# Kernel optimization log

Measured on AMD Instinct MI355X. Metric: run time of the kernel, lower is better.

Reference implementation:

```python
"""Hybrid bidirectional encoder trunk: DEPTH layers, each with parallel head groups (Hymba-style).

Each layer:
  h = RMSNorm(x)
  one combined input projection h @ w_in -> columns split into
      mLSTM group : q,k (centred depthwise conv + SiLU), v, output gate o,
                    input/forget gate pre-activations for forward and backward scans
      NA group    : q,k,v for 2-D neighbourhood attention on the 64-wide token grid
  mLSTM group: bidirectional chunkwise-parallel mLSTM (exp input gate, sigmoid forget gate,
               running-max stabiliser), directions summed, headwise RMSNorm, sigmoid output gate
  NA group   : each token attends to its min(8,ROWS) x 16 clamped grid neighbourhood with a learned
               per-head 2-D relative position bias; keys/values gathered per query grid row
  x = x + concat(mLSTM_out, NA_out) @ w_out
  x = x + relu(RMSNorm(x) @ w_ff1)^2 @ w_ff2
Final RMSNorm.

Inputs: x (BATCH, SEQ, D_MODEL) float32 plus per-layer stacked parameters (leading DEPTH axis).
Output: (BATCH, SEQ, D_MODEL).
"""
import jax, jax.numpy as jnp
from jax import lax
import numpy as np

D_MODEL = 1024
BATCH = 8
SEQ = 4096
DEPTH = 2

GRID_W = 64
D_MIX = D_MODEL
D_MLSTM = D_MIX // 2
D_NA = D_MIX - D_MLSTM
MLSTM_HEADS = 4
MLSTM_HD = D_MLSTM // MLSTM_HEADS
NA_HEADS = 8
NA_HD = D_NA // NA_HEADS
CHUNK = 64
CONV_K = 3
NA_KH_MAX = 8
NA_KW = 16
D_FF = 4 * D_MODEL
N_GATES = 4 * MLSTM_HEADS
D_IN = 4 * D_MLSTM + N_GATES + 3 * D_NA
EPS = 1e-6


def rms_norm(x, w):
    xf = x.astype(jnp.float32)
    y = xf * lax.rsqrt(jnp.mean(xf * xf, axis=-1, keepdims=True) + EPS)
    return (y * w.astype(jnp.float32)).astype(x.dtype)


def centered_dwconv(x, w, b):
    c = x.shape[-1]
    y = lax.conv_general_dilated(
        x, w[:, None, :].astype(x.dtype), window_strides=(1,),
        padding=[(CONV_K // 2, CONV_K // 2)],
        dimension_numbers=("NWC", "WIO", "NWC"), feature_group_count=c)
    return y + b.astype(x.dtype)


def mlstm_chunkwise(q, k, v, i_pre, f_pre):
    """One-direction mLSTM. q,k,v (B,H,S,Dh) f32; i_pre,f_pre (B,H,S) f32 -> (B,H,S,Dh)."""
    bsz, nh, s, dh = q.shape
    nc = s // CHUNK
    q = q.reshape(bsz, nh, nc, CHUNK, dh)
    k = k.reshape(bsz, nh, nc, CHUNK, dh) * (dh ** -0.5)
    v = v.reshape(bsz, nh, nc, CHUNK, dh)
    logf = jax.nn.log_sigmoid(f_pre).reshape(bsz, nh, nc, CHUNK)
    ig = i_pre.reshape(bsz, nh, nc, CHUNK)
    b = jnp.cumsum(logf, axis=-1)
    total = b[..., -1]

    a = total[..., None] - b + ig
    m_loc = jnp.max(a, axis=-1)
    wa = jnp.exp(a - m_loc[..., None])
    c_loc = jnp.einsum("bhnlv,bhnlk->bhnvk", wa[..., None] * v, k)
    n_loc = jnp.einsum("bhnl,bhnlk->bhnk", wa, k)

    def step(carry, inp):
        c_st, n_st, m_st = carry
        tot, ml, cl, nl = inp
        m_new = jnp.maximum(tot + m_st, ml)
        s_old = jnp.exp(tot + m_st - m_new)
        s_loc = jnp.exp(ml - m_new)
        c_new = s_old[..., None, None] * c_st + s_loc[..., None, None] * cl
        n_new = s_old[..., None] * n_st + s_loc[..., None] * nl
        return (c_new, n_new, m_new), (c_st, n_st, m_st)

    init = (jnp.zeros((bsz, nh, dh, dh), jnp.float32),
            jnp.zeros((bsz, nh, dh), jnp.float32),
            jnp.zeros((bsz, nh), jnp.float32))
    xs = (jnp.moveaxis(total, 2, 0), jnp.moveaxis(m_loc, 2, 0),
          jnp.moveaxis(c_loc, 2, 0), jnp.moveaxis(n_loc, 2, 0))
    _, (c_prev, n_prev, m_prev) = lax.scan(step, init, xs)
    c_prev = jnp.moveaxis(c_prev, 0, 2)
    n_prev = jnp.moveaxis(n_prev, 0, 2)
    m_prev = jnp.moveaxis(m_prev, 0, 2)

    tri = jnp.tril(jnp.ones((CHUNK, CHUNK), dtype=bool))
    dmat = b[..., :, None] - b[..., None, :] + ig[..., None, :]
    dmat = jnp.where(tri, dmat, -jnp.inf)
    inter = b + m_prev[..., None]
    m = jnp.maximum(inter, jnp.max(dmat, axis=-1))
    w_inter = jnp.exp(inter - m)
    p = jnp.exp(dmat - m[..., None]) * jnp.einsum("bhnjd,bhnsd->bhnjs", q, k)
    num = (w_inter[..., None] * jnp.einsum("bhnvk,bhnjk->bhnjv", c_prev, q)
           + jnp.einsum("bhnjs,bhnsv->bhnjv", p, v))
    den = w_inter * jnp.einsum("bhnk,bhnjk->bhnj", n_prev, q) + jnp.sum(p, axis=-1)
    h = num / jnp.maximum(jnp.abs(den), jnp.exp(-m))[..., None]
    return h.reshape(bsz, nh, s, dh)


def mlstm_mixer(q, k, v, o_pre, gates, gate_b, norm_w):
    """Bidirectional mLSTM head group. q,k,v,o_pre (B,S,D_MLSTM); gates (B,S,N_GATES)."""
    bsz, s, _ = v.shape
    f32 = jnp.float32

    def heads(t):
        return t.astype(f32).reshape(bsz, s, MLSTM_HEADS, MLSTM_HD).transpose(0, 2, 1, 3)

    qh, kh, vh = heads(q), heads(k), heads(v)
    g = (gates.astype(f32) + gate_b.astype(f32)).reshape(bsz, s, 4, MLSTM_HEADS)
    g = g.transpose(2, 0, 3, 1)
    h_fwd = mlstm_chunkwise(qh, kh, vh, g[0], g[1])

    def flip(t):
        return jnp.flip(t, axis=2)

    h_bwd = flip(mlstm_chunkwise(flip(qh), flip(kh), flip(vh), flip(g[2]), flip(g[3])))
    h = h_fwd + h_bwd
    h = h * lax.rsqrt(jnp.mean(h * h, axis=-1, keepdims=True) + EPS)
    h = h.transpose(0, 2, 1, 3).reshape(bsz, s, D_MLSTM) * norm_w.astype(f32)
    return (jax.nn.sigmoid(o_pre.astype(f32)) * h).astype(v.dtype)


def neighbourhood_attention(q, k, v, rpb):
    """2-D neighbourhood attention on the (ROWS, GRID_W) grid. q,k,v (B,S,D_NA); rpb (H,2*KH_MAX-1,2*KW-1)."""
    bsz, s, _ = q.shape
    rows = s // GRID_W
    kh = min(NA_KH_MAX, rows)

    def grid(t):
        return t.reshape(bsz, rows, GRID_W, NA_HEADS, NA_HD)

    qg = grid(q) * (NA_HD ** -0.5)
    kg, vg = grid(k), grid(v)
    cols = np.arange(GRID_W)
    c_start = np.clip(cols - NA_KW // 2, 0, GRID_W - NA_KW)
    col_idx = c_start[:, None] + np.arange(NA_KW)[None, :]
    rel_c = col_idx - cols[:, None] + NA_KW - 1
    rpb_c = rpb[:, :, rel_c]

    def row_block(args):
        r, q_row = args
        rs = jnp.clip(r - kh // 2, 0, rows - kh)
        k_band = lax.dynamic_slice_in_dim(kg, rs, kh, axis=1)
        v_band = lax.dynamic_slice_in_dim(vg, rs, kh, axis=1)
        k_win = k_band[:, :, col_idx]
        v_win = v_band[:, :, col_idx]
        rel_r = rs + jnp.arange(kh) - r + NA_KH_MAX - 1
        bias = rpb_c[:, rel_r].transpose(0, 2, 1, 3)
        sc = jnp.einsum("bchd,brcwhd->bhcrw", q_row, k_win).astype(jnp.float32)
        sc = sc + bias[None].astype(jnp.float32)
        p = jax.nn.softmax(sc.reshape(bsz, NA_HEADS, GRID_W, kh * NA_KW), axis=-1)
        p = p.reshape(bsz, NA_HEADS, GRID_W, kh, NA_KW).astype(v.dtype)
        return jnp.einsum("bhcrw,brcwhd->bchd", p, v_win)

    out = lax.map(row_block, (jnp.arange(rows), jnp.moveaxis(qg, 1, 0)))
    return jnp.moveaxis(out, 0, 1).reshape(bsz, s, D_NA)


def setup_inputs(seed: int = 0) -> dict:
    key = jax.random.key(seed)
    ks = jax.random.split(key, 16)

    def nrm(k, shape, scale):
        return jax.random.normal(k, shape, jnp.float32) * scale

    x = nrm(ks[0], (BATCH, SEQ, D_MODEL), 1.0)
    norm1_w = 1.0 + nrm(ks[1], (DEPTH, D_MODEL), 0.02)
    w_in = nrm(ks[2], (DEPTH, D_MODEL, D_IN), D_MODEL ** -0.5)
    conv_w = nrm(ks[3], (DEPTH, CONV_K, 2 * D_MLSTM), CONV_K ** -0.5)
    conv_b = nrm(ks[4], (DEPTH, 2 * D_MLSTM), 0.02)
    f_bias = jnp.linspace(3.0, 6.0, MLSTM_HEADS, dtype=jnp.float32)
    i_bias = jnp.zeros((MLSTM_HEADS,), jnp.float32)
    base = jnp.concatenate([i_bias, f_bias, i_bias, f_bias])
    gate_b = base[None, :] + nrm(ks[5], (DEPTH, N_GATES), 0.1)
    mlstm_norm_w = 1.0 + nrm(ks[6], (DEPTH, D_MLSTM), 0.02)
    rpb = nrm(ks[7], (DEPTH, NA_HEADS, 2 * NA_KH_MAX - 1, 2 * NA_KW - 1), 0.1)
    w_out = nrm(ks[8], (DEPTH, D_MIX, D_MODEL), D_MIX ** -0.5)
    norm2_w = 1.0 + nrm(ks[9], (DEPTH, D_MODEL), 0.02)
    w_ff1 = nrm(ks[10], (DEPTH, D_MODEL, D_FF), D_MODEL ** -0.5)
    w_ff2 = nrm(ks[11], (DEPTH, D_FF, D_MODEL), D_FF ** -0.5)
    final_norm_w = 1.0 + nrm(ks[12], (D_MODEL,), 0.02)
    return {"x": x, "norm1_w": norm1_w, "w_in": w_in, "conv_w": conv_w, "conv_b": conv_b,
            "gate_b": gate_b, "mlstm_norm_w": mlstm_norm_w, "rpb": rpb, "w_out": w_out,
            "norm2_w": norm2_w, "w_ff1": w_ff1, "w_ff2": w_ff2, "final_norm_w": final_norm_w}


def reference(x, norm1_w, w_in, conv_w, conv_b, gate_b, mlstm_norm_w, rpb, w_out,
              norm2_w, w_ff1, w_ff2, final_norm_w):
    splits = np.cumsum([D_MLSTM, D_MLSTM, D_MLSTM, D_MLSTM, N_GATES, D_NA, D_NA]).tolist()
    for l in range(DEPTH):
        h = rms_norm(x, norm1_w[l])
        proj = h @ w_in[l]
        q_m, k_m, v_m, o_m, gates, q_n, k_n, v_n = jnp.split(proj, splits, axis=-1)
        qk = jax.nn.silu(centered_dwconv(jnp.concatenate([q_m, k_m], axis=-1), conv_w[l], conv_b[l]))
        q_m, k_m = qk[..., :D_MLSTM], qk[..., D_MLSTM:]
        y_m = mlstm_mixer(q_m, k_m, v_m, o_m, gates, gate_b[l], mlstm_norm_w[l])
        y_n = neighbourhood_attention(q_n, k_n, v_n, rpb[l])
        y = jnp.concatenate([y_m.astype(x.dtype), y_n.astype(x.dtype)], axis=-1)
        x = x + y @ w_out[l]
        h = rms_norm(x, norm2_w[l])
        x = x + jnp.square(jax.nn.relu(h @ w_ff1[l])) @ w_ff2[l]
    return rms_norm(x, final_norm_w)
```

## Files before the change

### kernel.hip

```cpp
#include <hip/hip_runtime.h>
#include <hip/hip_cooperative_groups.h>
#include <cstdio>
namespace cg = cooperative_groups;

#ifndef MULTI_LAUNCH
#define MULTI_LAUNCH 0
#endif
#ifndef PHASE_MASK
#define PHASE_MASK 0xffff
#endif
#define PH_ON(k) ((PHASE_MASK >> (k)) & 1)
#ifndef REPEAT_MASK
#define REPEAT_MASK 0
#endif
#define REP(k) ((REPEAT_MASK >> (k)) & 1)

#define LAS __attribute__((address_space(3)))
typedef unsigned short bf16_t;
typedef short bf16x8 __attribute__((ext_vector_type(8)));
typedef short s16x4 __attribute__((ext_vector_type(4)));
typedef float f32x4 __attribute__((ext_vector_type(4)));
typedef unsigned u32x4 __attribute__((ext_vector_type(4)));
typedef unsigned u32x2 __attribute__((ext_vector_type(2)));
typedef unsigned ssq_t;
// ... 239 lines not shown
    if (!S.next(0, cur)) return;
    f32x4 acc[2][2][4][2];
#pragma unroll
    for (int a = 0; a < 2; ++a)
#pragma unroll
        for (int b = 0; b < 2; ++b)
#pragma unroll
            for (int m = 0; m < 4; ++m)
#pragma unroll
                for (int n = 0; n < 2; ++n) acc[a][b][m][n] = (f32x4){0.f, 0.f, 0.f, 0.f};
    bf16x8 At[4][2], B0[2][2], B1[2][2];
    ssq_t pv[8] = {0u, 0u, 0u, 0u, 0u, 0u, 0u, 0u};
    const char* cA = (const char*)g.A + (size_t)cur.pm * tstepA; const char* cB = (const char*)g.Bt + (size_t)cur.pn * tstepB;
    PG8_STAGE(PG8_SB(0, 0), cB, voffB); PG8_STAGE(PG8_SA(0, 0), cA, voffA); PG8_STAGE(PG8_SB(0, 1), cB + hstepB, voffB); PG8_STAGE(PG8_SA(0, 1), cA + hstepA, voffA);
    if (wr == 1) PG8_BAR;
    PG8_WAIT_V(4); PG8_BAR;
    PG8_STAGE(PG8_SB(1, 0), cB + kstep, voffB); PG8_STAGE(PG8_SA(1, 0), cA + kstep, voffA); PG8_STAGE(PG8_SB(1, 1), cB + hstepB + kstep, voffB);
    PG8_WAIT_V(6); PG8_BAR;
    for (;;) {
        const bool has_next = S.next(ui + 1, nxt);
        const char* nA = has_next ? (const char*)g.A + (size_t)nxt.pm * tstepA : cA; const char* nB = has_next ? (const char*)g.Bt + (size_t)nxt.pn * tstepB : cB;
        for (int t = 0; t < nt; t += 2) {
            const bool last = (t == nt - 2);
            const char* a1 = cA + (size_t)(t + 1) * kstep;
            const char* a2 = last ? nA : cA + (size_t)(t + 2) * kstep; const char* b2 = last ? nB : cB + (size_t)(t + 2) * kstep;
            const char* a3 = a2 + kstep; const char* b3 = b2 + kstep;
            if (Epi::HAS_PRE && last) E.pre(cur, wr, fr, pv);
            PG8_LDB(B0, 0, 0); PG8_SCHED; PG8_LDA(At, 0, 0); PG8_STAGE(PG8_SA(1, 1), a1 + hstepA, voffA);
            PG8_WAIT_L(8); PG8_BAR; PG8_WAIT_L(0); PG8_MMA(0, 0, At, B0); PG8_BAR; PG8_SCHED;
            PG8_LDB(B1, 0, 1); PG8_STAGE(PG8_SB(0, 0), b2, voffB);
            PG8_BAR; PG8_WAIT_L(0); PG8_MMA(0, 1, At, B1); PG8_BAR;
            PG8_LDA(At, 0, 1); PG8_STAGE(PG8_SA(0, 0), a2, voffA);
            PG8_BAR; PG8_WAIT_L(0); PG8_MMA(1, 0, At, B0); PG8_BAR; PG8_SCHED;
            PG8_STAGE(PG8_SB(0, 1), b2 + hstepB, voffB);
            PG8_WAIT_V(6); PG8_BAR; PG8_MMA(1, 1, At, B1); PG8_BAR;
            PG8_LDB(B0, 1, 0); PG8_SCHED; PG8_LDA(At, 1, 0); PG8_STAGE(PG8_SA(0, 1), a2 + hstepA, voffA);
            PG8_WAIT_L(8); PG8_BAR; PG8_WAIT_L(0); PG8_MMA(0, 0, At, B0); PG8_BAR; PG8_SCHED;
            PG8_LDB(B1, 1, 1); PG8_STAGE(PG8_SB(1, 0), b3, voffB);
            PG8_BAR; PG8_WAIT_L(0); PG8_MMA(0, 1, At, B1); PG8_BAR;
            PG8_LDA(At, 1, 1); PG8_STAGE(PG8_SA(1, 0), a3, voffA);
            PG8_BAR; PG8_WAIT_L(0); PG8_MMA(1, 0, At, B0); PG8_BAR; PG8_SCHED;
            PG8_STAGE(PG8_SB(1, 1), b3 + hstepB, voffB);
            PG8_WAIT_V(6); PG8_BAR; PG8_MMA(1, 1, At, B1); PG8_BAR;
        }
        E(acc, cur, wr, wc, fr, fq, pv);
        if (!has_next) break;
#pragma unroll
        for (int a = 0; a < 2; ++a)
#pragma unroll
            for (int b = 0; b < 2; ++b)
#pragma unroll
                for (int m = 0; m < 4; ++m)
#pragma unroll
                    for (int n = 0; n < 2; ++n) acc[a][b][m][n] = (f32x4){0.f, 0.f, 0.f, 0.f};
        cur = nxt; cA = nA; cB = nB; ++ui;
    }
    PG8_WAIT_V(0);
    if (wr == 0) PG8_BAR;
    PG8_BAR;
#undef PG8_SA
#undef PG8_SB
#undef PG8_STAGE
#undef PG8_LDA
#undef PG8_LDB
#undef PG8_MMA
#undef PG8_WAIT_V
#undef PG8_WAIT_L
#undef PG8_BAR
#undef PG8_SCHED
}
}

struct WtDesc { const float* src; const float* scale; bf16_t* dst; int ldsrc, K, kt, nt, nsrc0, nvalid; };
__device__ __forceinline__ WtDesc wt_desc(const Params& p, int t) {
    WtDesc d; unsigned char* ws = p.ws;
    const int l = t / 3264; int r = t % 3264;
    if (r < 960) { d.kt = r / 60; d.nt = r % 60; d.src = p.w_in + (size_t)l * DM * 3600; d.ldsrc = 3600; d.scale = p.norm1_w + l * DM; d.dst = (bf16_t*)(ws + WS_WIN) + (size_t)l * NINP * DM; d.K = DM;
        const int n0 = d.nt * 64; if (n0 < 2048) { d.nsrc0 = n0; d.nvalid = 64; } else if (n0 < 3584) { d.nsrc0 = n0 + 16; d.nvalid = 64; } else if (n0 == 3584) { d.nsrc0 = 2048; d.nvalid = 16; } else { d.nsrc0 = 0; d.nvalid = 0; } }
    else if (r < 1216) { r -= 960; d.kt = r / 16; d.nt = r % 16; d.src = p.w_out + (size_t)l * DM * DM; d.ldsrc = DM; d.scale = nullptr; d.dst = (bf16_t*)(ws + WS_WOUT) + (size_t)l * DM * DM; d.K = DM; d.nsrc0 = d.nt * 64; d.nvalid = 64; }
    else if (r < 2240) { r -= 1216; d.kt = r / 64; d.nt = r % 64; d.src = p.w_ff1 + (size_t)l * DM * DFF; d.ldsrc = DFF; d.scale = p.norm2_w + l * DM; d.dst = (bf16_t*)(ws + WS_WFF1) + (size_t)l * DFF * DM; d.K = DM; d.nsrc0 = d.nt * 64; d.nvalid = 64; }
    else { r -= 2240; d.kt = r / 16; d.nt = r % 16; d.src = p.w_ff2 + (size_t)l * DFF * DM; d.ldsrc = DM; d.scale = nullptr; d.dst = (bf16_t*)(ws + WS_WFF2) + (size_t)l * DM * DFF; d.K = DFF; d.nsrc0 = d.nt * 64; d.nvalid = 64; }
    return d;
}
__device__ __forceinline__ void prep_phase(const Params& p, LAS unsigned char* lds, int lo, int hi, bool with_x) {
    const int tid = opaque_tid();
    unsigned char* ws = p.ws;
    constexpr int NT = 4;
    __syncthreads();
    for (int t = lo + blockIdx.x; t < hi; t += NT * gridDim.x) {
        WtDesc d[NT]; f32x4 v[NT][2]; float sc[NT][2]; bool has[NT];
#pragma unroll
        for (int q = 0; q < NT; ++q) { const int tq = t + q * gridDim.x; has[q] = tq < hi; d[q] = wt_desc(p, has[q] ? tq : t);
#pragma unroll
            for (int it = 0; it < 2; ++it) { const int kk = (tid >> 4) + 32 * it, n4 = (tid & 15) * 4;
                v[q][it] = (f32x4){0.f, 0.f, 0.f, 0.f};
                if (n4 < d[q].nvalid) v[q][it] = __builtin_nontemporal_load((const f32x4*)(d[q].src + (size_t)(d[q].kt * 64 + kk) * d[q].ldsrc + d[q].nsrc0 + n4));
                sc[q][it] = d[q].scale ? d[q].scale[d[q].kt * 64 + kk] : 1.0f; } }
#pragma unroll
        for (int q = 0; q < NT; ++q) { LAS float* T = (LAS float*)lds + q * 4160;
#pragma unroll
            for (int it = 0; it < 2; ++it) { const int kk = (tid >> 4) + 32 * it, n4 = (tid & 15) * 4;
#pragma unroll
                for (int e = 0; e < 4; ++e) T[(n4 + e) * 65 + kk] = v[q][it][e] * sc[q][it]; } }
        __syncthreads();
#pragma unroll
        for (int q = 0; q < NT; ++q) if (has[q]) { const LAS float* T = (const LAS float*)lds + q * 4160; const int n = tid >> 3, k8 = (tid & 7) * 8; float f[8];
#pragma unroll
            for (int e = 0; e < 8; ++e) f[e] = T[n * 65 + k8 + e];
            u32x4 w; w.x = cvt_pk_bf16(f[0], f[1]); w.y = cvt_pk_bf16(f[2], f[3]); w.z = cvt_pk_bf16(f[4], f[5]); w.w = cvt_pk_bf16(f[6], f[7]);
            *(u32x4*)(d[q].dst + (size_t)(d[q].nt * 64 + n) * d[q].K + d[q].kt * 64 + k8) = w; }
        __syncthreads();
    }
    if (!with_x) return;
    const int wave = tid >> 6, lane = tid & 63;
    bf16_t* XB = (bf16_t*)(ws + WS_XB); ssq_t* ssq = (ssq_t*)(ws + WS_SSQ);
    for (int t = blockIdx.x; t < MROWS / 16; t += gridDim.x) {
        f32x4 v[2][4];
#pragma unroll
        for (int q = 0; q < 2; ++q) { const f32x4* xr = (const f32x4*)(p.x + (size_t)(t * 16 + wave * 2 + q) * DM);
#pragma unroll
            for (int it = 0; it < 4; ++it) v[q][it] = __builtin_nontemporal_load(xr + it * 64 + lane); }
#pragma unroll
        for (int q = 0; q < 2; ++q) { const int row = t * 16 + wave * 2 + q; float s = 0.f;
#pragma unroll
            for (int it = 0; it < 4; ++it) { const f32x4 x = v[q][it]; s += (x[0] * x[0] + x[1] * x[1]) + (x[2] * x[2] + x[3] * x[3]);
                u32x2 w; w.x = cvt_pk_bf16(x[0], x[1]); w.y = cvt_pk_bf16(x[2], x[3]); *(u32x2*)(XB + (size_t)row * DM + (it * 64 + lane) * 4) = w; }
#pragma unroll
            for (int o = 32; o >= 1; o >>= 1) s += __shfl_xor(s, o);
            if (lane == 0) ssq[row] = ssq_enc(s); }
    }
    for (int i = blockIdx.x * 512 + tid; i < 4 * MROWS; i += gridDim.x * 512) ssq[MROWS + i] = 0u;
}

__device__ __forceinline__ void conv_phase(const Params& p, int l) {
    const int tid = opaque_tid(), cgp = tid & 127, rg = tid >> 7, c0 = cgp * 8;
    const bf16_t* PROJ = (const bf16_t*)(p.ws + WS_R1); bf16_t* QKC = (bf16_t*)(p.ws + WS_QKC);
    const float* cw = p.conv_w + (size_t)l * 3 * 1024; const float* cb = p.conv_b + (size_t)l * 1024;
    float w0[8], w1[8], w2[8], bb[8];
#pragma unroll
    for (int e = 0; e < 8; ++e) { w0[e] = cw[c0 + e]; w1[e] = cw[1024 + c0 + e]; w2[e] = cw[2048 + c0 + e]; bb[e] = cb[c0 + e]; }
    const float ksc = (c0 >= 512) ? 0.08838834764831845f : 1.0f;
    for (int t = blockIdx.x; t < MROWS / 16; t += gridDim.x) {
        const int r0 = t * 16 + rg * 4;
        u32x4 rw[6];
#pragma unroll
        for (int q = 0; q < 6; ++q) {
            const bool ok = !((q == 0 && (r0 & (SEQ - 1)) == 0) || (q == 5 && ((r0 + 3) & (SEQ - 1)) == SEQ - 1));
            rw[q] = (u32x4){0u, 0u, 0u, 0u};
            if (ok) rw[q] = *(const u32x4*)(PROJ + (size_t)(r0 - 1 + q) * NPROJ + c0);
        }
#pragma unroll
        for (int i = 0; i < 4; ++i) {
            float y[8];
#pragma unroll
            for (int e2 = 0; e2 < 4; ++e2) {
                const float a0 = bf_lo(rw[i][e2]), a1 = bf_hi(rw[i][e2]), b0 = bf_lo(rw[i + 1][e2]), b1 = bf_hi(rw[i + 1][e2]), c0f = bf_lo(rw[i + 2][e2]), c1f = bf_hi(rw[i + 2][e2]);
                y[2 * e2] = w0[2 * e2] * a0 + w1[2 * e2] * b0 + w2[2 * e2] * c0f + bb[2 * e2];
                y[2 * e2 + 1] = w0[2 * e2 + 1] * a1 + w1[2 * e2 + 1] * b1 + w2[2 * e2 + 1] * c1f + bb[2 * e2 + 1];
            }
#pragma unroll
            for (int e = 0; e < 8; ++e) y[e] = y[e] / (1.0f + __expf(-y[e])) * ksc;
            u32x4 w; w.x = cvt_pk_bf16(y[0], y[1]); w.y = cvt_pk_bf16(y[2], y[3]); w.z = cvt_pk_bf16(y[4], y[5]); w.w = cvt_pk_bf16(y[6], y[7]);
            *(u32x4*)(QKC + (size_t)(r0 + i) * DM + c0) = w;
        }
    }
}

constexpr int NA_VSTR = 144;
constexpr int NA_KR = 0, NA_VR = 8 * 64 * 128, NA_MRG = NA_VR + 8 * 64 * NA_VSTR, NA_BT = NA_MRG + 4 * 18 * 64 * 4, NA_END = NA_BT + 15 * 32 * 4;
static_assert(NA_END <= LDS_BYTES - 16, "NA LDS");
__device__ __forceinline__ void na_phase(const Params& p, int l, LAS unsigned char* lds, bool probe = false) {
    const int tid = opaque_tid(), w = __builtin_amdgcn_readfirstlane(tid >> 6), lane = tid & 63, g = lane >> 4, c = lane & 15;
    bf16_t* PROJ = (bf16_t*)(p.ws + WS_R1);
    const int half = w >> 2, qt = w & 3, c0 = qt * 16;
    const int wsn = (c0 - 8 < 0) ? 0 : ((c0 - 8 > 32) ? 32 : c0 - 8);
    const int qc = c0 + c;
    const int cs = (qc - 8 < 0) ? 0 : ((qc - 8 > 48) ? 48 : qc - 8);
    int rc[2][4];
#pragma unroll
    for (int kt = 0; kt < 2; ++kt)
#pragma unroll
        for (int i = 0; i < 4; ++i) { const int kc = wsn + kt * 16 + 4 * g + i; rc[kt][i] = ((kc >= cs) && (kc < cs + 16)) ? (kc - qc + 15) : 31; }
    const int skey = tid >> 3, sch = tid & 7;
    const int skoff = skey * 128 + ((sch ^ (skey & 7)) * 16), svoff = skey * NA_VSTR + sch * 16;
    LAS float* bt = (LAS float*)(lds + NA_BT);
    for (int task = blockIdx.x; task < 256; task += gridDim.x) {
        const int head = task & 7, strip = (task >> 3) & 3, b = task >> 5;
        const int r0 = strip * 16;
        const bf16_t* kvbase = PROJ + ((size_t)b * SEQ + skey) * NPROJ + 2560 + head * 64 + sch * 8;
        int rs = (r0 - 4 < 0) ? 0 : ((r0 - 4 > 56) ? 56 : r0 - 4);
        __syncthreads();
        { u32x4 kk8[8], vv8[8];
#pragma unroll
          for (int j = 0; j < 8; ++j) { const bf16_t* src = kvbase + (size_t)(rs + j) * 64 * NPROJ; kk8[j] = *(const u32x4*)src; vv8[j] = *(const u32x4*)(src + 512); }
#pragma unroll
          for (int j = 0; j < 8; ++j) { const int slot = (rs + j) & 7; *(LAS u32x4*)(lds + NA_KR + slot * 8192 + skoff) = kk8[j]; *(LAS u32x4*)(lds + NA_VR + slot * 9216 + svoff) = vv8[j]; } }
        if (tid < 480) { const int br_ = tid >> 5, bc_ = tid & 31; bt[tid] = (bc_ < 31) ? p.rpb[(size_t)l * 8 * 465 + (size_t)head * 465 + br_ * 31 + bc_] * 1.4426950408889634f : -1e30f; }
        bf16x8 qf[2];
        { const size_t qtok = (size_t)b * SEQ + (size_t)r0 * 64 + c0 + c;
#pragma unroll
          for (int kk = 0; kk < 2; ++kk) qf[kk] = *(const bf16x8*)(PROJ + qtok * NPROJ + 2048 + head * 64 + kk * 32 + g * 8); }
        LDS_BARRIER();
        float breg[4][2][4]; int boff = 0x7fffffff;
#pragma unroll 1
        for (int ri = 0; ri < 16; ++ri) {
            const int r = r0 + ri;
            if (rs - r != boff) { boff = rs - r;
#pragma unroll
                for (int j = 0; j < 4; ++j)
#pragma unroll
                    for (int kt = 0; kt < 2; ++kt)
#pragma unroll
                        for (int i = 0; i < 4; ++i) breg[j][kt][i] = bt[(boff + 4 * half + j + 7) * 32 + rc[kt][i]]; }
            const size_t qtok = (size_t)b * SEQ + (size_t)r * 64 + c0 + c;
            const int rn = (ri < 15) ? r + 1 : r;
            const int rsn = (rn - 4 < 0) ? 0 : ((rn - 4 > 56) ? 56 : rn - 4);
            const bool slide = rsn != rs;
            const bf16_t* nsrc = kvbase + (size_t)(rsn + 7) * 64 * NPROJ;
            const u32x4 nk = *(const u32x4*)nsrc, nv = *(const u32x4*)(nsrc + 512);
            bf16x8 qfn[2];
            { const size_t qtokn = (size_t)b * SEQ + (size_t)rn * 64 + c0 + c;
#pragma unroll
              for (int kk = 0; kk < 2; ++kk) qfn[kk] = *(const bf16x8*)(PROJ + qtokn * NPROJ + 2048 + head * 64 + kk * 32 + g * 8); }
            __builtin_amdgcn_sched_barrier(0);
            f32x4 sc[4][2];
#pragma unroll
            for (int j = 0; j < 4; ++j) { const int slot = (rs + 4 * half + j) & 7;
#pragma unroll
                for (int kt = 0; kt < 2; ++kt) { f32x4 a = (f32x4){0.f, 0.f, 0.f, 0.f}; const int key = wsn + kt * 16 + c;
#pragma unroll
                    for (int kk = 0; kk < 2; ++kk) { const bf16x8 kfr = *(const LAS bf16x8*)(lds + NA_KR + slot * 8192 + key * 128 + (((kk * 4 + g) ^ (key & 7)) * 16)); a = mfma16(kfr, qf[kk], a); }
                    sc[j][kt] = a; } }
            float mrun = -1e30f;
#pragma unroll
            for (int j = 0; j < 4; ++j) {
#pragma unroll
                for (int kt = 0; kt < 2; ++kt)
#pragma unroll
                    for (int i = 0; i < 4; ++i) { const float sv = sc[j][kt][i] * 0.18033688011112042f + breg[j][kt][i]; sc[j][kt][i] = sv; mrun = fmaxf(mrun, sv); } }
            mrun = fmaxf(mrun, __shfl_xor(mrun, 16)); mrun = fmaxf(mrun, __shfl_xor(mrun, 32));
            float lrun = 0.f;
#pragma unroll
            for (int j = 0; j < 4; ++j)
#pragma unroll
                for (int kt = 0; kt < 2; ++kt)
#pragma unroll
                    for (int i = 0; i < 4; ++i) { const float pv = __builtin_amdgcn_exp2f(sc[j][kt][i] - mrun); sc[j][kt][i] = pv; lrun += pv; }
            lrun += __shfl_xor(lrun, 16); lrun += __shfl_xor(lrun, 32);
            f32x4 O[4];
#pragma unroll
            for (int dt = 0; dt < 4; ++dt) O[dt] = (f32x4){0.f, 0.f, 0.f, 0.f};
#pragma unroll
            for (int j = 0; j < 4; ++j) { const int slot = (rs + 4 * half + j) & 7;
                u32x4 pw; pw.x = cvt_pk_bf16(sc[j][0][0], sc[j][0][1]); pw.y = cvt_pk_bf16(sc[j][0][2], sc[j][0][3]); pw.z = cvt_pk_bf16(sc[j][1][0], sc[j][1][1]); pw.w = cvt_pk_bf16(sc[j][1][2], sc[j][1][3]);
                const bf16x8 pf = __builtin_bit_cast(bf16x8, pw);
                LAS unsigned char* vb = lds + NA_VR + slot * 9216 + (wsn + 4 * g + (c >> 2)) * NA_VSTR + (c & 3) * 8;
#pragma unroll
                for (int dt = 0; dt < 4; ++dt) { const s16x4 t0 = tr_read(vb + dt * 32), t1 = tr_read(vb + 16 * NA_VSTR + dt * 32); O[dt] = mfma16(cat4(t0, t1), pf, O[dt]); }
            }
            LDS_BARRIER();
            LAS float* MRG = (LAS float*)(lds + NA_MRG) + qt * 18 * 64 + lane;
            if (half == 1) { MRG[0] = mrun; MRG[64] = lrun;
#pragma unroll
                for (int dt = 0; dt < 4; ++dt)
#pragma unroll
                    for (int i = 0; i < 4; ++i) MRG[(2 + dt * 4 + i) * 64] = O[dt][i]; }
            if (slide) { const int slot = (rsn + 7) & 7; *(LAS u32x4*)(lds + NA_KR + slot * 8192 + skoff) = nk; *(LAS u32x4*)(lds + NA_VR + slot * 9216 + svoff) = nv; }
            LDS_BARRIER();
            if (half == 0) {
                const float m1 = MRG[0], l1 = MRG[64];
                const float m = fmaxf(mrun, m1), a0 = __builtin_amdgcn_exp2f(mrun - m), a1 = __builtin_amdgcn_exp2f(m1 - m);
                const float inv = 1.0f / (lrun * a0 + l1 * a1);
#pragma unroll
                for (int dt = 0; dt < 4; ++dt) { f32x4 o;
#pragma unroll
                    for (int i = 0; i < 4; ++i) o[i] = (O[dt][i] * a0 + MRG[(2 + dt * 4 + i) * 64] * a1) * inv;
                    u32x2 wv; wv.x = cvt_pk_bf16(o[0], o[1]); wv.y = cvt_pk_bf16(o[2], o[3]);
                    if (probe) *(u32x2*)(PROJ + (size_t)MROWS * NPROJ + qtok * 512 + head * 64 + dt * 16 + 4 * g) = wv; else *(u32x2*)(PROJ + qtok * NPROJ + 2048 + head * 64 + dt * 16 + 4 * g) = wv; }
            }
            rs = rsn; qf[0] = qfn[0]; qf[1] = qfn[1];
        }
    }
    __syncthreads();
}

constexpr int ML_QSTR = 272, ML_VSTR = 112, ML_PSTR = 144, ML_SCB = 1536;
constexpr int ML_QS = 0, ML_KS = ML_QS + 2 * 64 * ML_QSTR, ML_VS = ML_KS + 2 * 64 * ML_QSTR, ML_VG = ML_VS + 2 * 64 * ML_VSTR, ML_PS = ML_VG + 2 * 64 * ML_VSTR,
              ML_CS = ML_PS + 2 * 64 * ML_PSTR, ML_SC = ML_CS + 2 * 48 * ML_QSTR, ML_END = ML_SC + 3 * ML_SCB;
static_assert(ML_END <= LDS_BYTES - 16, "mLSTM LDS");
#define ML_TOK(n, j) (tokb + (size_t)(dir ? (SEQ - 1 - ((n) * 64 + (j))) : ((n) * 64 + (j))))
__device__ __forceinline__ void mpre_phase(const Params& p, int l) {
    const int tid = opaque_tid(), w = tid >> 6, lane = tid & 63, g = lane >> 4, c = lane & 15;
    const bf16_t* QKC = (const bf16_t*)(p.ws + WS_QKC); const float* G = (const float*)(p.ws + WS_G); bf16_t* PBUF = (bf16_t*)(p.ws + WS_PBUF);
    for (int inst = blockIdx.x * 8 + w; inst < 4096; inst += gridDim.x * 8) {
        const int n = inst & 63, dir = (inst >> 6) & 1, h = (inst >> 7) & 3, b = inst >> 9;
        const size_t tokb = (size_t)b * SEQ;
        const size_t tk = ML_TOK(n, lane);
        const float ig = G[tk * 16 + (2 * dir) * 4 + h] + p.gate_b[l * 16 + (2 * dir) * 4 + h], fp = G[tk * 16 + (2 * dir + 1) * 4 + h] + p.gate_b[l * 16 + (2 * dir + 1) * 4 + h];
        bf16x8 kf[4][4], qf[4][4];
#pragma unroll
        for (int mt = 0; mt < 4; ++mt) { const size_t tkm = ML_TOK(n, 16 * mt + c);
#pragma unroll
            for (int kk = 0; kk < 4; ++kk) { kf[mt][kk] = *(const bf16x8*)(QKC + tkm * DM + 512 + h * 128 + kk * 32 + g * 8); qf[mt][kk] = *(const bf16x8*)(QKC + tkm * DM + h * 128 + kk * 32 + g * 8); } }
        float bcum = fminf(fp, 0.f) - __logf(1.0f + __expf(-fabsf(fp)));
#pragma unroll
        for (int o = 1; o < 64; o <<= 1) { const float t_ = __shfl_up(bcum, o); if (lane >= o) bcum += t_; }
        const float u = ig - bcum; float cm = u;
#pragma unroll
        for (int o = 1; o < 64; o <<= 1) { const float t_ = __shfl_up(cm, o); if (lane >= o) cm = fmaxf(cm, t_); }
        { float* sl = (float*)(p.ws + WS_SCAL) + (size_t)inst * 192; sl[lane] = bcum; sl[64 + lane] = u; sl[128 + lane] = cm; }
        bf16_t* pb = PBUF + (size_t)inst * 4096;
#pragma unroll
        for (int mt = 0; mt < 4; ++mt)
#pragma unroll
            for (int nt = 0; nt < 4; ++nt) { u32x2 pw = (u32x2){0u, 0u};
                if (mt <= nt) { f32x4 a = (f32x4){0.f, 0.f, 0.f, 0.f};
#pragma unroll
                    for (int kk = 0; kk < 4; ++kk) a = mfma16(kf[mt][kk], qf[nt][kk], a);
                    const float cmj = __shfl(cm, 16 * nt + c); float pv[4];
#pragma unroll
                    for (int i = 0; i < 4; ++i) { const int s_ = 16 * mt + 4 * g + i; const float us = __shfl(u, s_); pv[i] = (s_ <= 16 * nt + c) ? __expf(us - cmj) * a[i] : 0.f; }
                    pw.x = cvt_pk_bf16(pv[0], pv[1]); pw.y = cvt_pk_bf16(pv[2], pv[3]); }
                *(u32x2*)(pb + (16 * nt + c) * 64 + 16 * mt + 4 * g) = pw; }
    }
}

__device__ __forceinline__ void mlstm_phase(const Params& p, int l, LAS unsigned char* lds) {
    const int tid = opaque_tid(), w = __builtin_amdgcn_readfirstlane(tid >> 6), lane = tid & 63, g = lane >> 4, c = lane & 15;
    bf16_t* PROJ = (bf16_t*)(p.ws + WS_R1); const bf16_t* QKC = (const bf16_t*)(p.ws + WS_QKC); const float* G = (const float*)(p.ws + WS_G);
    const bf16_t* PBUF = (const bf16_t*)(p.ws + WS_PBUF);
    for (int task = blockIdx.x; task < 256; task += gridDim.x) {
        const int xq = task & 7, yq = task >> 3, vs = yq & 3, dir = (yq >> 2) & 1, bh = xq + 8 * (yq >> 3), h = bh & 3, b = bh >> 2;
        const size_t tokb = (size_t)b * SEQ;
        const bf16_t* pbase = PBUF + (size_t)(((b * 4 + h) * 2 + dir) * 64) * 4096 + (tid >> 3) * 64 + (tid & 7) * 8;
        const float gbi = p.gate_b[l * 16 + (2 * dir) * 4 + h], gbf = p.gate_b[l * 16 + (2 * dir + 1) * 4 + h];
        float mprev_chain = 0.f;
        __syncthreads();
        for (int i = tid; i < 48 * ML_QSTR / 4; i += 512) ((LAS unsigned*)(lds + ML_CS))[i] = 0u;
#define ML_GLOAD(n) do { const float* sl_ = scal + (size_t)(n) * 192; g_b = sl_[lane]; g_u = sl_[64 + lane]; g_cm = sl_[128 + lane]; } while (0)
#define ML_SCAN(sci) do { \
            const float Mj_ = fmaxf(mprev_chain, g_cm); \
            const float M63_ = __builtin_bit_cast(float, __builtin_amdgcn_readlane(__builtin_bit_cast(int, Mj_), 63)), tot_ = __builtin_bit_cast(float, __builtin_amdgcn_readlane(__builtin_bit_cast(int, g_b), 63)); \
            LAS float* sc_ = (LAS float*)(lds + ML_SC + (sci) * ML_SCB); \
            sc_[lane] = g_b; sc_[128 + lane] = Mj_; sc_[192 + lane] = __expf(g_u - M63_); sc_[320 + lane] = __expf(g_cm - Mj_); \
            if (lane == 0) { sc_[256] = __expf(mprev_chain - M63_); sc_[257] = mprev_chain; } \
            mprev_chain = tot_ + M63_; } while (0)
        const float* scal = (const float*)(p.ws + WS_SCAL) + (size_t)(((b * 4 + h) * 2 + dir) * 64) * 192;
        float g_b = 0.f, g_u = 0.f, g_cm = 0.f;
        if (w == 7) { ML_GLOAD(0); ML_SCAN(0); ML_GLOAD(1); ML_SCAN(1); }
        u32x4 qreg[1][2], kreg[1][2], vreg[1], preg[1];
        const long dtok = dir ? -1 : 1;
        const bf16_t* qp0 = QKC + ML_TOK(0, tid >> 4) * DM + h * 128 + (tid & 15) * 8;
        const bf16_t* vp = PROJ + ML_TOK(0, tid >> 2) * NPROJ + 1024 + h * 128 + vs * 32 + (tid & 3) * 8;
        const bf16_t* pp = pbase;
#define ML_LOAD(n, rs_) do { \
            qreg[rs_][0] = *(const u32x4*)(qp0); kreg[rs_][0] = *(const u32x4*)(qp0 + 512); \
            qreg[rs_][1] = *(const u32x4*)(qp0 + dtok * 32 * DM); kreg[rs_][1] = *(const u32x4*)(qp0 + dtok * 32 * DM + 512); \
            preg[rs_] = *(const u32x4*)(pp); \
            if (tid < 256) vreg[rs_] = *(const u32x4*)(vp); \
            qp0 += dtok * 64 * DM; vp += dtok * 64 * NPROJ; pp += 4096; } while (0)
#define ML_STORE(bufi, sci, rs_) do { \
// ... 80 lines not shown
#pragma unroll 1
        for (int n2 = 0; n2 < 64; n2 += 2) {
            { constexpr int buf = 0, nb = 1; const int n = n2; ML_STEP_BODY }
            { constexpr int buf = 1, nb = 0; const int n = n2 + 1; ML_STEP_BODY }
        }
#undef ML_STEP_BODY
#undef ML_SCAN
#undef ML_GLOAD
#undef ML_LOAD
#undef ML_STORE
    }
}
#undef ML_TOK

__device__ __forceinline__ void combine_phase(const Params& p, int l) {
    const int tid = opaque_tid(), wave = tid >> 6, lane = tid & 63, col = lane * 8;
    bf16_t* PROJ = (bf16_t*)(p.ws + WS_R1);
    float nw[8];
#pragma unroll
    for (int e = 0; e < 8; ++e) nw[e] = p.mnorm_w[l * 512 + col + e];
    for (int t32 = blockIdx.x; t32 < MROWS / 32; t32 += gridDim.x) {
        u32x4 hf[4], hb[4], ov[4];
#pragma unroll
        for (int q = 0; q < 4; ++q) { const bf16_t* base = PROJ + (size_t)(t32 * 32 + wave * 4 + q) * NPROJ;
            hf[q] = *(const u32x4*)(base + col); hb[q] = *(const u32x4*)(base + 512 + col); ov[q] = *(const u32x4*)(base + 1536 + col); }
#pragma unroll
        for (int q = 0; q < 4; ++q) {
            float hv[8], ss = 0.f;
#pragma unroll
            for (int e = 0; e < 4; ++e) { hv[2 * e] = bf_lo(hf[q][e]) + bf_lo(hb[q][e]); hv[2 * e + 1] = bf_hi(hf[q][e]) + bf_hi(hb[q][e]); ss += hv[2 * e] * hv[2 * e] + hv[2 * e + 1] * hv[2 * e + 1]; }
            ss += __shfl_xor(ss, 1); ss += __shfl_xor(ss, 2); ss += __shfl_xor(ss, 4); ss += __shfl_xor(ss, 8);
            const float rs = rsqrtf(ss * (1.0f / 128.0f) + EPS);
            float y[8];
#pragma unroll
            for (int e = 0; e < 4; ++e) { const float o0 = bf_lo(ov[q][e]), o1 = bf_hi(ov[q][e]);
                y[2 * e] = hv[2 * e] * rs * nw[2 * e] / (1.0f + __expf(-o0)); y[2 * e + 1] = hv[2 * e + 1] * rs * nw[2 * e + 1] / (1.0f + __expf(-o1)); }
            u32x4 wv; wv.x = cvt_pk_bf16(y[0], y[1]); wv.y = cvt_pk_bf16(y[2], y[3]); wv.z = cvt_pk_bf16(y[4], y[5]); wv.w = cvt_pk_bf16(y[6], y[7]);
            *(u32x4*)(PROJ + (size_t)(t32 * 32 + wave * 4 + q) * NPROJ + 1536 + col) = wv;
        }
    }
}

__device__ __forceinline__ void final_phase(const Params& p) {
    const int tid = opaque_tid(); const ssq_t* ssq = (const ssq_t*)(p.ws + WS_SSQ) + 4 * MROWS; const bf16_t* XB = (const bf16_t*)(p.ws + WS_XB);
    const int c8 = (tid & 127) * 8;
    const f32x4 fw0 = *(const f32x4*)(p.fnorm_w + c8), fw1 = *(const f32x4*)(p.fnorm_w + c8 + 4);
    for (int r16 = blockIdx.x; r16 < MROWS / 16; r16 += gridDim.x) {
        u32x4 v[4]; float rs[4];
#pragma unroll
        for (int q = 0; q < 4; ++q) { const int row = r16 * 16 + q * 4 + (tid >> 7); v[q] = *(const u32x4*)(XB + (size_t)row * DM + c8); rs[q] = ssq_dec(ssq[row]); }
#pragma unroll
        for (int q = 0; q < 4; ++q) { const int row = r16 * 16 + q * 4 + (tid >> 7); const float r_ = rsqrtf(rs[q] * (1.0f / DM) + EPS);
            const f32x4 a = (f32x4){bf_lo(v[q].x), bf_hi(v[q].x), bf_lo(v[q].y), bf_hi(v[q].y)}, b = (f32x4){bf_lo(v[q].z), bf_hi(v[q].z), bf_lo(v[q].w), bf_hi(v[q].w)};
            float* op = p.out + (size_t)row * DM + c8;
            *(f32x4*)op = a * r_ * fw0; *(f32x4*)(op + 4) = b * r_ * fw1; }
    }
}

__device__ __forceinline__ void gates_phase(const Params& p, int l, const ssq_t* ssq) {
    const int tid = opaque_tid(), w = tid >> 6, lane = tid & 63, g = lane >> 4, c = lane & 15;
    const bf16_t* XB = (const bf16_t*)(p.ws + WS_XB); const bf16_t* Wg = (const bf16_t*)(p.ws + WS_WIN) + (size_t)l * NINP * DM + (size_t)NPROJ * DM;
    float* G = (float*)(p.ws + WS_G);
    for (int rb = blockIdx.x; rb < MROWS / 128; rb += gridDim.x) {
        const int row0 = rb * 128 + w * 16;
        const bf16_t* ap = XB + (size_t)(row0 + c) * DM + g * 8; const bf16_t* bp = Wg + (size_t)c * DM + g * 8;
        f32x4 acc = (f32x4){0.f, 0.f, 0.f, 0.f};
#pragma unroll 16
        for (int kk = 0; kk < 32; ++kk) { const bf16x8 a = *(const bf16x8*)(ap + kk * 32), b = *(const bf16x8*)(bp + kk * 32); acc = mfma16(a, b, acc); }
#pragma unroll
        for (int i = 0; i < 4; ++i) { const int row = row0 + 4 * g + i; G[(size_t)row * 16 + c] = acc[i] * rsqrtf(ssq_dec(ssq[row]) * (1.0f / DM) + EPS); }
    }
}

__global__ void __launch_bounds__(512, 2) fwd_kernel(Params p) {
    extern __shared__ __attribute__((aligned(16))) unsigned char smem[];
    LAS unsigned char* lds = (LAS unsigned char*)smem;
    unsigned char* ws = p.ws;
    bf16_t* XB = (bf16_t*)(ws + WS_XB); bf16_t* R1 = (bf16_t*)(ws + WS_R1); float* G = (float*)(ws + WS_G); ssq_t* ssq = (ssq_t*)(ws + WS_SSQ);
    volatile LAS unsigned* xst = (volatile LAS unsigned*)(lds + LDS_BYTES - 16);
    if (threadIdx.x < 4) xst[threadIdx.x] = 0u;
    __syncthreads();
    XcdBarrier xbar = xcd_barrier_post((unsigned*)(ws + WS_BAR), xst);
    for (int ph = p.ph_lo; ph < p.ph_hi; ++ph) {
        if (ph == 0) { prep_phase(p, lds, 0, 960, true); }
        else if (ph == 15) { if (PH_ON(8)) final_phase(p); }
        else {
            const int l = (ph - 1) / 7, sub = (ph - 1) % 7;
            pg8::StaticOrder S;
            if (sub == 0) { if (PH_ON(1)) {
                pg8::Gemm g; g.A = XB; g.Bt = (const bf16_t*)(ws + WS_WIN) + (size_t)l * NINP * DM; g.M = MROWS; g.N = NPROJ; g.K = DM; g.lda = DM;
                S.init(MROWS, NPROJ, gridDim.x, blockIdx.x);
                pg8::EpiProj E; E.P = R1; E.G = G; E.ssq = ssq + (size_t)(2 * l) * MROWS;
                pg8::gemm_phase(lds, g, S, E);
                if (REP(1)) pg8::gemm_phase(lds, g, S, E);
                gates_phase(p, l, E.ssq); }
            } else if (sub == 1) {
                { const int na_first = (blockIdx.x >> 3) & 1;
#pragma unroll 1
                  for (int pass = 0; pass < 2; ++pass) { if ((pass ^ na_first) == 1) na_phase(p, l, lds); else { conv_phase(p, l); if (l == 0) prep_phase(p, lds, 960, 6528, false); } } }
            } else if (sub == 2) {
                if (PH_ON(4)) { mpre_phase(p, l); xcd_barrier(xbar); mlstm_phase(p, l, lds); }
                if (REP(4)) mlstm_phase(p, l, lds);
            } else if (sub == 3) {
                if (PH_ON(5)) combine_phase(p, l);
            } else if (sub == 4) { if (PH_ON(6)) {
                pg8::Gemm g; g.A = R1 + 1536; g.Bt = (const bf16_t*)(ws + WS_WOUT) + (size_t)l * DM * DM; g.M = MROWS; g.N = DM; g.K = DM; g.lda = NPROJ;
                S.init(MROWS, DM, gridDim.x, blockIdx.x);
                pg8::EpiResid E; E.XinF = (l == 0) ? p.x : nullptr; E.XinB = XB; E.XoutF = nullptr; E.XB = XB; E.ssq = ssq + (size_t)(2 * l + 1) * MROWS;
                pg8::gemm_phase(lds, g, S, E); }
            } else if (sub == 5) { if (PH_ON(7)) {
                pg8::Gemm g; g.A = XB; g.Bt = (const bf16_t*)(ws + WS_WFF1) + (size_t)l * DFF * DM; g.M = MROWS; g.N = DFF; g.K = DM; g.lda = DM;
                S.init(MROWS, DFF, gridDim.x, blockIdx.x);
                pg8::EpiFF1 E; E.H = R1; E.ssq = ssq + (size_t)(2 * l + 1) * MROWS;
                pg8::gemm_phase(lds, g, S, E);
                if (REP(7)) pg8::gemm_phase(lds, g, S, E); }
            } else { if (PH_ON(9)) {
                pg8::Gemm g; g.A = R1; g.Bt = (const bf16_t*)(ws + WS_WFF2) + (size_t)l * DM * DFF; g.M = MROWS; g.N = DM; g.K = DFF; g.lda = HLD;
                S.init(MROWS, DM, gridDim.x, blockIdx.x);
                pg8::EpiResid E; E.XinF = nullptr; E.XinB = XB; E.XoutF = nullptr; E.XB = XB; E.ssq = ssq + (size_t)(2 * l + 2) * MROWS;
                pg8::gemm_phase(lds, g, S, E); }
            }
        }
        if (ph + 1 < p.ph_hi) { if (p.ph_lo < 0) cg::this_grid().sync(); else xcd_barrier(xbar); }
        if (REP(10) && ph == 3) { for (int q = 0; q < 10; ++q) xcd_barrier(xbar); }
    }
}

extern "C" void kernel_launch(void* const* d_in, const int* in_sizes, int n_in, void* d_out, int out_size, void* d_ws, size_t ws_size, hipStream_t stream) {
    static int grid = 0;
    if (grid == 0) {
        int dev = 0, cus = 0, per_cu = 0;
        (void)hipGetDevice(&dev);
        (void)hipDeviceGetAttribute(&cus, hipDeviceAttributeMultiprocessorCount, dev);
        if (hipFuncSetAttribute((const void*)fwd_kernel, hipFuncAttributeMaxDynamicSharedMemorySize, LDS_BYTES) != hipSuccess) fprintf(stderr, "hipFuncSetAttribute failed\n");
        (void)hipOccupancyMaxActiveBlocksPerMultiprocessor(&per_cu, (const void*)fwd_kernel, 512, LDS_BYTES);
        if (per_cu < 1) { fprintf(stderr, "occupancy query says %d blocks per CU\n", per_cu); per_cu = 1; }
        grid = cus * per_cu;
        if (ws_size < WS_END) fprintf(stderr, "workspace too small: %zu < %zu\n", ws_size, (size_t)WS_END);
    }
    Params p{};
    p.x = (const float*)d_in[0]; p.norm1_w = (const float*)d_in[1]; p.w_in = (const float*)d_in[2]; p.conv_w = (const float*)d_in[3]; p.conv_b = (const float*)d_in[4];
    p.gate_b = (const float*)d_in[5]; p.mnorm_w = (const float*)d_in[6]; p.rpb = (const float*)d_in[7]; p.w_out = (const float*)d_in[8]; p.norm2_w = (const float*)d_in[9];
    p.w_ff1 = (const float*)d_in[10]; p.w_ff2 = (const float*)d_in[11]; p.fnorm_w = (const float*)d_in[12];
    p.out = (float*)d_out; p.ws = (unsigned char*)d_ws;
    (void)hipMemsetAsync((unsigned char*)d_ws + WS_BAR, 0, 16384, stream);
#if MULTI_LAUNCH
    for (int ph = 0; ph < 16; ++ph) { p.ph_lo = ph; p.ph_hi = ph + 1; hipLaunchKernelGGL(fwd_kernel, dim3(grid), dim3(512), LDS_BYTES, stream, p); }
#else
    p.ph_lo = 0; p.ph_hi = 16;
    void* args[] = {&p};
    hipError_t e = hipLaunchCooperativeKernel((const void*)fwd_kernel, dim3(grid), dim3(512), args, LDS_BYTES, stream);
    if (e != hipSuccess) fprintf(stderr, "cooperative launch failed: %s (grid %d)\n", hipGetErrorString(e), grid);
#endif
}
```

Baseline: 2.181 ms.

## Move all weight prep into phase 0 and split NA merge across both halves

```diff
diff --git a/kernel.hip b/kernel.hip
--- a/kernel.hip
+++ b/kernel.hip
@@ -345,15 +345,14 @@
     else { r -= 2240; d.kt = r / 16; d.nt = r % 16; d.src = p.w_ff2 + (size_t)l * DFF * DM; d.ldsrc = DM; d.scale = nullptr; d.dst = (bf16_t*)(ws + WS_WFF2) + (size_t)l * DM * DFF; d.K = DFF; d.nsrc0 = d.nt * 64; d.nvalid = 64; }
     return d;
 }
-__device__ __forceinline__ void prep_phase(const Params& p, LAS unsigned char* lds, int lo, int hi, bool with_x) {
+__device__ __forceinline__ void prep_phase(const Params& p, LAS unsigned char* lds) {
     const int tid = opaque_tid();
     unsigned char* ws = p.ws;
     constexpr int NT = 4;
-    __syncthreads();
-    for (int t = lo + blockIdx.x; t < hi; t += NT * gridDim.x) {
+    for (int t = blockIdx.x; t < 6528; t += NT * gridDim.x) {
         WtDesc d[NT]; f32x4 v[NT][2]; float sc[NT][2]; bool has[NT];
 #pragma unroll
-        for (int q = 0; q < NT; ++q) { const int tq = t + q * gridDim.x; has[q] = tq < hi; d[q] = wt_desc(p, has[q] ? tq : t);
+        for (int q = 0; q < NT; ++q) { const int tq = t + q * gridDim.x; has[q] = tq < 6528; d[q] = wt_desc(p, has[q] ? tq : t);
 #pragma unroll
             for (int it = 0; it < 2; ++it) { const int kk = (tid >> 4) + 32 * it, n4 = (tid & 15) * 4;
                 v[q][it] = (f32x4){0.f, 0.f, 0.f, 0.f};
@@ -374,7 +373,6 @@
             *(u32x4*)(d[q].dst + (size_t)(d[q].nt * 64 + n) * d[q].K + d[q].kt * 64 + k8) = w; }
         __syncthreads();
     }
-    if (!with_x) return;
     const int wave = tid >> 6, lane = tid & 63;
     bf16_t* XB = (bf16_t*)(ws + WS_XB); ssq_t* ssq = (ssq_t*)(ws + WS_SSQ);
     for (int t = blockIdx.x; t < MROWS / 16; t += gridDim.x) {
@@ -430,7 +428,7 @@
 }
 
 constexpr int NA_VSTR = 144;
-constexpr int NA_KR = 0, NA_VR = 8 * 64 * 128, NA_MRG = NA_VR + 8 * 64 * NA_VSTR, NA_BT = NA_MRG + 4 * 18 * 64 * 4, NA_END = NA_BT + 15 * 32 * 4;
+constexpr int NA_KR = 0, NA_VR = 8 * 64 * 128, NA_MRG = NA_VR + 8 * 64 * NA_VSTR, NA_BT = NA_MRG + 2 * 4 * 10 * 64 * 4, NA_END = NA_BT + 15 * 32 * 4;
 static_assert(NA_END <= LDS_BYTES - 16, "NA LDS");
 __device__ __forceinline__ void na_phase(const Params& p, int l, LAS unsigned char* lds, bool probe = false) {
     const int tid = opaque_tid(), w = __builtin_amdgcn_readfirstlane(tid >> 6), lane = tid & 63, g = lane >> 4, c = lane & 15;
@@ -522,24 +520,24 @@
                 for (int dt = 0; dt < 4; ++dt) { const s16x4 t0 = tr_read(vb + dt * 32), t1 = tr_read(vb + 16 * NA_VSTR + dt * 32); O[dt] = mfma16(cat4(t0, t1), pf, O[dt]); }
             }
             LDS_BARRIER();
-            LAS float* MRG = (LAS float*)(lds + NA_MRG) + qt * 18 * 64 + lane;
-            if (half == 1) { MRG[0] = mrun; MRG[64] = lrun;
-#pragma unroll
-                for (int dt = 0; dt < 4; ++dt)
-#pragma unroll
-                    for (int i = 0; i < 4; ++i) MRG[(2 + dt * 4 + i) * 64] = O[dt][i]; }
+            LAS float* MS = (LAS float*)(lds + NA_MRG) + (half * 4 + qt) * 10 * 64 + lane;
+            const LAS float* MR = (const LAS float*)(lds + NA_MRG) + ((half ^ 1) * 4 + qt) * 10 * 64 + lane;
+            const f32x4 kp0 = half ? O[2] : O[0], kp1 = half ? O[3] : O[1], sd0 = half ? O[0] : O[2], sd1 = half ? O[1] : O[3];
+            MS[0] = mrun; MS[64] = lrun;
+#pragma unroll
+            for (int i = 0; i < 4; ++i) { MS[(2 + i) * 64] = sd0[i]; MS[(6 + i) * 64] = sd1[i]; }
             if (slide) { const int slot = (rsn + 7) & 7; *(LAS u32x4*)(lds + NA_KR + slot * 8192 + skoff) = nk; *(LAS u32x4*)(lds + NA_VR + slot * 9216 + svoff) = nv; }
             LDS_BARRIER();
-            if (half == 0) {
-                const float m1 = MRG[0], l1 = MRG[64];
+            {
+                const float m1 = MR[0], l1 = MR[64];
                 const float m = fmaxf(mrun, m1), a0 = __builtin_amdgcn_exp2f(mrun - m), a1 = __builtin_amdgcn_exp2f(m1 - m);
                 const float inv = 1.0f / (lrun * a0 + l1 * a1);
-#pragma unroll
-                for (int dt = 0; dt < 4; ++dt) { f32x4 o;
-#pragma unroll
-                    for (int i = 0; i < 4; ++i) o[i] = (O[dt][i] * a0 + MRG[(2 + dt * 4 + i) * 64] * a1) * inv;
-                    u32x2 wv; wv.x = cvt_pk_bf16(o[0], o[1]); wv.y = cvt_pk_bf16(o[2], o[3]);
-                    if (probe) *(u32x2*)(PROJ + (size_t)MROWS * NPROJ + qtok * 512 + head * 64 + dt * 16 + 4 * g) = wv; else *(u32x2*)(PROJ + qtok * NPROJ + 2048 + head * 64 + dt * 16 + 4 * g) = wv; }
+                f32x4 o0, o1;
+#pragma unroll
+                for (int i = 0; i < 4; ++i) { o0[i] = (kp0[i] * a0 + MR[(2 + i) * 64] * a1) * inv; o1[i] = (kp1[i] * a0 + MR[(6 + i) * 64] * a1) * inv; }
+                u32x2 w0, w1; w0.x = cvt_pk_bf16(o0[0], o0[1]); w0.y = cvt_pk_bf16(o0[2], o0[3]); w1.x = cvt_pk_bf16(o1[0], o1[1]); w1.y = cvt_pk_bf16(o1[2], o1[3]);
+                bf16_t* op = PROJ + qtok * NPROJ + 2048 + head * 64 + half * 32 + 4 * g;
+                *(u32x2*)op = w0; *(u32x2*)(op + 16) = w1;
             }
             rs = rsn; qf[0] = qfn[0]; qf[1] = qfn[1];
         }
@@ -786,7 +784,7 @@
     __syncthreads();
     XcdBarrier xbar = xcd_barrier_post((unsigned*)(ws + WS_BAR), xst);
     for (int ph = p.ph_lo; ph < p.ph_hi; ++ph) {
-        if (ph == 0) { prep_phase(p, lds, 0, 960, true); }
+        if (ph == 0) { if (PH_ON(0)) prep_phase(p, lds); if (REP(0)) prep_phase(p, lds); }
         else if (ph == 15) { if (PH_ON(8)) final_phase(p); }
         else {
             const int l = (ph - 1) / 7, sub = (ph - 1) % 7;
@@ -801,7 +799,7 @@
             } else if (sub == 1) {
                 { const int na_first = (blockIdx.x >> 3) & 1;
 #pragma unroll 1
-                  for (int pass = 0; pass < 2; ++pass) { if ((pass ^ na_first) == 1) na_phase(p, l, lds); else { conv_phase(p, l); if (l == 0) prep_phase(p, lds, 960, 6528, false); } } }
+                  for (int pass = 0; pass < 2; ++pass) { if ((pass ^ na_first) == 1) na_phase(p, l, lds); else conv_phase(p, l); } }
             } else if (sub == 2) {
                 if (PH_ON(4)) { mpre_phase(p, l); xcd_barrier(xbar); mlstm_phase(p, l, lds); }
                 if (REP(4)) mlstm_phase(p, l, lds);
```

Measured after the change: 2.175 ms. Within noise of the previous version (-0.3%).
